# Performance work log

Measured on AMD Instinct MI355X. Metric: run time of the kernel, lower is better.

The kernel has to match this reference:

```python
"""Interleaved hybrid decoder trunk: 4 post-norm (DeepNorm) layers.

Layer i uses token mixer (i mod 2) alone:
  mixer 0 = Griffin/Hawk recurrent block with RG-LRU (causal conv4 + gated linear recurrence),
  mixer 1 = causal multi-scale pooling mixer (PoolFormer style, windows 2/4/8/16).
Every layer: x <- LN(alpha*x + mixer(x)); x <- LN(alpha*x + sqReLU_MLP(x));
             x <- x + (p[i] @ W_ple) * sigmoid(x @ W_gate + b_gate).

Inputs:  x (BATCH, SEQ, D_MODEL) f32, p (DEPTH, BATCH, SEQ, 256) f32, plus weights.
Output:  (BATCH, SEQ, D_MODEL).
"""
import jax, jax.numpy as jnp
from jax import lax

D_MODEL = 1024
BATCH = 8
SEQ = 4096
DEPTH = 4

N_MIXERS = 2
N_A = (DEPTH + 1) // 2
N_B = DEPTH // 2

D_RNN = 3 * D_MODEL // 2
LRU_HEADS = 12
LRU_BW = D_RNN // LRU_HEADS
CONV_WIDTH = 4
LRU_C = 8.0

D_POOL = D_MODEL
POOL_WINDOWS = (2, 4, 8, 16)
POOL_GROUPS = len(POOL_WINDOWS)
POOL_GW = D_POOL // POOL_GROUPS

D_FF = 4 * D_MODEL
PLE_DIM = 256
ALPHA = (2 * DEPTH) ** 0.25
BETA = (8 * DEPTH) ** (-0.25)
LN_EPS = 1e-5


def layer_norm(x, g, b):
    xf = x.astype(jnp.float32)
    mu = jnp.mean(xf, axis=-1, keepdims=True)
    var = jnp.mean(jnp.square(xf - mu), axis=-1, keepdims=True)
    y = (xf - mu) * lax.rsqrt(var + LN_EPS)
    return (y * g.astype(jnp.float32) + b.astype(jnp.float32)).astype(x.dtype)


def causal_depthwise_conv(u, w, b):
    s = u.shape[1]
    up = jnp.pad(u, ((0, 0), (CONV_WIDTH - 1, 0), (0, 0)))
    out = b
    for k in range(CONV_WIDTH):
        out = out + up[:, k:k + s] * w[k]
    return out


def _lin_rec_combine(left, right):
    a1, b1 = left
    a2, b2 = right
    return a1 * a2, a2 * b1 + b2


def rg_lru(u, wa, ba, wx, bx, lam):
    bsz, s, _ = u.shape
    uh = u.reshape(bsz, s, LRU_HEADS, LRU_BW)
    r = jax.nn.sigmoid(jnp.einsum('bshi,hij->bshj', uh, wa).reshape(bsz, s, D_RNN) + ba)
    ig = jax.nn.sigmoid(jnp.einsum('bshi,hij->bshj', uh, wx).reshape(bsz, s, D_RNN) + bx)
    log_a = -LRU_C * r.astype(jnp.float32) * jax.nn.softplus(-lam.astype(jnp.float32))
    a = jnp.exp(log_a)
    mult = jnp.sqrt(-jnp.expm1(2.0 * log_a))
    mult = mult.at[:, 0].set(1.0)
    bterm = mult * (ig * u).astype(jnp.float32)
    _, h = lax.associative_scan(_lin_rec_combine, (a, bterm), axis=1)
    return h.astype(u.dtype)


def recurrent_mixer(x, w_in, conv_w, conv_b, wa, ba, wx, bx, lam, w_out):
    proj = x @ w_in
    u, y = proj[..., :D_RNN], proj[..., D_RNN:]
    u = causal_depthwise_conv(u, conv_w, conv_b)
    h = rg_lru(u, wa, ba, wx, bx, lam)
    return (h * jax.nn.gelu(y)) @ w_out


def pooling_mixer(x, w_in, w_grp, b_grp, scale, w_out):
    u = x @ w_in
    s = u.shape[1]
    pos = jnp.arange(s, dtype=jnp.int32)
    outs = []
    for g, w in enumerate(POOL_WINDOWS):
        ug = u[..., g * POOL_GW:(g + 1) * POOL_GW].astype(jnp.float32)
        cs = jnp.cumsum(ug, axis=1)
        cs_prev = jnp.pad(cs, ((0, 0), (w, 0), (0, 0)))[:, :s]
        cnt = jnp.minimum(pos + 1, w).astype(jnp.float32)[None, :, None]
        outs.append((cs - cs_prev) / cnt - ug)
    z = jnp.stack(outs, axis=2).astype(u.dtype)
    z = jnp.einsum('bsgi,gij->bsgj', z, w_grp).reshape(u.shape) + b_grp
    return (z * scale) @ w_out


def sq_relu_mlp(x, w1, w2):
    h = jax.nn.relu(x @ w1)
    return (h * h) @ w2


def setup_inputs(seed: int = 0) -> dict:
    key = jax.random.key(seed)
    ks = jax.random.split(key, 26)
    f32 = jnp.float32

    def nrm(k, shape, scale):
        return jax.random.normal(k, shape, f32) * scale

    a_c = jax.random.uniform(ks[8], (N_A, D_RNN), f32, minval=0.9, maxval=0.999)
    a0 = a_c ** (1.0 / LRU_C)
    lam = jnp.log(a0) - jnp.log1p(-a0)
    return {
        "x": nrm(ks[0], (BATCH, SEQ, D_MODEL), 1.0),
        "p": nrm(ks[1], (DEPTH, BATCH, SEQ, PLE_DIM), 1.0),
        "lru_w_in": nrm(ks[2], (N_A, D_MODEL, 2 * D_RNN), D_MODEL ** -0.5),
        "lru_conv_w": nrm(ks[3], (N_A, CONV_WIDTH, D_RNN), CONV_WIDTH ** -0.5),
        "lru_conv_b": nrm(ks[4], (N_A, D_RNN), 0.01),
        "lru_wa": nrm(ks[5], (N_A, LRU_HEADS, LRU_BW, LRU_BW), LRU_BW ** -0.5),
        "lru_ba": nrm(ks[6], (N_A, D_RNN), 0.01),
        "lru_wx": nrm(ks[7], (N_A, LRU_HEADS, LRU_BW, LRU_BW), LRU_BW ** -0.5),
        "lru_bx": nrm(ks[9], (N_A, D_RNN), 0.01),
        "lru_lambda": lam,
        "lru_w_out": nrm(ks[10], (N_A, D_RNN, D_MODEL), BETA * D_RNN ** -0.5),
        "pool_w_in": nrm(ks[11], (N_B, D_MODEL, D_POOL), D_MODEL ** -0.5),
        "pool_w_grp": nrm(ks[12], (N_B, POOL_GROUPS, POOL_GW, POOL_GW), POOL_GW ** -0.5),
        "pool_b_grp": nrm(ks[13], (N_B, D_POOL), 0.01),
        "pool_scale": 1.0 + nrm(ks[14], (N_B, D_POOL), 0.1),
        "pool_w_out": nrm(ks[15], (N_B, D_POOL, D_MODEL), BETA * D_POOL ** -0.5),
        "ln_mix_g": 1.0 + nrm(ks[16], (DEPTH, D_MODEL), 0.05),
        "ln_mix_b": nrm(ks[17], (DEPTH, D_MODEL), 0.01),
        "mlp_w1": nrm(ks[18], (DEPTH, D_MODEL, D_FF), D_MODEL ** -0.5),
        "mlp_w2": nrm(ks[19], (DEPTH, D_FF, D_MODEL), BETA * D_FF ** -0.5),
        "ln_mlp_g": 1.0 + nrm(ks[20], (DEPTH, D_MODEL), 0.05),
        "ln_mlp_b": nrm(ks[21], (DEPTH, D_MODEL), 0.01),
        "ple_w": nrm(ks[22], (DEPTH, PLE_DIM, D_MODEL), PLE_DIM ** -0.5),
        "ple_gate_w": nrm(ks[23], (DEPTH, D_MODEL, D_MODEL), D_MODEL ** -0.5),
        "ple_gate_b": nrm(ks[24], (DEPTH, D_MODEL), 0.01),
    }


def reference(x, p, lru_w_in, lru_conv_w, lru_conv_b, lru_wa, lru_ba, lru_wx, lru_bx,
              lru_lambda, lru_w_out, pool_w_in, pool_w_grp, pool_b_grp, pool_scale,
              pool_w_out, ln_mix_g, ln_mix_b, mlp_w1, mlp_w2, ln_mlp_g, ln_mlp_b,
              ple_w, ple_gate_w, ple_gate_b):
    for i in range(DEPTH):
        slot = i // N_MIXERS
        if i % N_MIXERS == 0:
            m = recurrent_mixer(x, lru_w_in[slot], lru_conv_w[slot], lru_conv_b[slot],
                                lru_wa[slot], lru_ba[slot], lru_wx[slot], lru_bx[slot],
                                lru_lambda[slot], lru_w_out[slot])
        else:
            m = pooling_mixer(x, pool_w_in[slot], pool_w_grp[slot], pool_b_grp[slot],
                              pool_scale[slot], pool_w_out[slot])
        x = layer_norm(ALPHA * x + m, ln_mix_g[i], ln_mix_b[i])
        x = layer_norm(ALPHA * x + sq_relu_mlp(x, mlp_w1[i], mlp_w2[i]), ln_mlp_g[i], ln_mlp_b[i])
        gate = jax.nn.sigmoid(x @ ple_gate_w[i] + ple_gate_b[i])
        x = x + (p[i] @ ple_w[i]) * gate
    return x
```

## Files before the change

kernel.hip:

```cpp
#include <hip/hip_runtime.h>
#include <hip/hip_cooperative_groups.h>
#include <cstdio>
namespace cg = cooperative_groups;

#ifndef ONE_LAUNCH
#define ONE_LAUNCH 1
#endif

#define LAS __attribute__((address_space(3)))
typedef unsigned short bf16_t;
typedef short bf16x8 __attribute__((ext_vector_type(8)));
typedef float f32x4 __attribute__((ext_vector_type(4)));
typedef unsigned u32x4 __attribute__((ext_vector_type(4)));
typedef unsigned u32x2 __attribute__((ext_vector_type(2)));

constexpr int M_TOK = 32768, DM = 1024, DR = 1536, DFF = 4096, SEQ = 4096, PLE = 256;
constexpr float ALPHA_F = 1.681792830507429f;
constexpr float LN_EPS_F = 1e-5f;
constexpr int NTHR = 512;
constexpr int LDS_BYTES = 131072;

constexpr size_t MiB = 1024ull * 1024ull;
constexpr size_t OFF_WMIX = 0;
constexpr size_t OFF_WMLP = 12 * MiB;
constexpr size_t OFF_XB   = 32 * MiB;
constexpr size_t OFF_REG  = 96 * MiB;
constexpr size_t OFF_B1   = OFF_REG;
constexpr size_t OFF_B2   = OFF_REG + 96 * MiB;
constexpr size_t OFF_B3   = OFF_REG + 192 * MiB;
constexpr size_t OFF_B4   = OFF_REG + 288 * MiB;
constexpr size_t OFF_PB   = OFF_REG + 256 * MiB;
constexpr size_t OFF_SUMA = 480 * MiB;
constexpr size_t OFF_SUMH = 483 * MiB;
constexpr size_t OFF_NSP  = 486 * MiB;
constexpr size_t WA_IN = 0, WA_GT = 3145728, WA_OUT = 3932160;
constexpr size_t WB_IN = 0, WB_GT = 1048576, WB_OUT = 1310720;
constexpr size_t WM_W1 = 0, WM_W2 = 4194304, WM_PLE = 8388608, WM_PG = 8650752;

struct Args { const float* in[25]; float* out; unsigned char* ws; int ph_lo, ph_hi; };

__device__ __forceinline__ int tid_() { int t = threadIdx.x; asm volatile("" : "+v"(t)); return t; }
__device__ __forceinline__ int bid_() { int t = blockIdx.x; asm volatile("" : "+s"(t)); return t; }
__device__ __forceinline__ int gdim_() { int t = gridDim.x; asm volatile("" : "+s"(t)); return t; }
__device__ __forceinline__ unsigned cvt_pk_bf16(float lo, float hi) { unsigned r; asm volatile("v_cvt_pk_bf16_f32 %0, %1, %2" : "=v"(r) : "v"(lo), "v"(hi)); return r; }
__device__ __forceinline__ float bf_lo(unsigned w) { return __uint_as_float(w << 16); }
__device__ __forceinline__ float bf_hi(unsigned w) { return __uint_as_float(w & 0xffff0000u); }
__device__ __forceinline__ float fast_exp(float x) { return __builtin_amdgcn_exp2f(x * 1.4426950408889634f); }
__device__ __forceinline__ float sigmoidf_(float x) { return __builtin_amdgcn_rcpf(1.0f + __builtin_amdgcn_exp2f(-1.4426950408889634f * x)); }
__device__ __forceinline__ float gelu_tanh(float v) { const float in = v + 0.044715f * v * v * v; return v * __builtin_amdgcn_rcpf(1.0f + __builtin_amdgcn_exp2f(-2.302208198f * in)); }
__device__ __forceinline__ void unpack8(const u32x4 w, float (&f)[8]) {
    f[0] = bf_lo(w.x); f[1] = bf_hi(w.x); f[2] = bf_lo(w.y); f[3] = bf_hi(w.y); f[4] = bf_lo(w.z); f[5] = bf_hi(w.z); f[6] = bf_lo(w.w); f[7] = bf_hi(w.w); }
__device__ __forceinline__ u32x4 pack8(const float (&f)[8]) { u32x4 w; w.x = cvt_pk_bf16(f[0], f[1]); w.y = cvt_pk_bf16(f[2], f[3]); w.z = cvt_pk_bf16(f[4], f[5]); w.w = cvt_pk_bf16(f[6], f[7]); return w; }

namespace pg8 {
constexpr int BM = 256, BK = 64, HALF = 128, HTB = HALF * BK * 2, STAGE_BYTES = 8 * HTB, NXCD = 8, WGM = 8;
__device__ __forceinline__ int lds_byte(int r, int c) { const int st = (r >> 4) * 2 + (c >> 5), rr = r & 15, cc = c & 31, ob = rr * 64 + cc * 2; return st * 1024 + (ob ^ (((ob >> 9) & 1) << 5)); }
__device__ __forceinline__ void stage_rc(int b, int& R, int& C) { const int st = b / 1024, sb = b % 1024, swz = sb ^ (((sb >> 9) & 1) << 5); R = (st >> 1) * 16 + swz / 64; C = (st & 1) * 32 + (swz % 64) / 2; }
__device__ __forceinline__ int perm32(int rho) { const int n = rho >> 4, i = rho & 15; return 8 * (i >> 2) + 4 * n + (i & 3); }

struct Unit { int pm, pn; };
struct Gemm { const bf16_t* A; const bf16_t* Bt; int M, N, K, lda, a_shift, a_step; };

struct StaticOrder {
    int nM, nN, nwg, G, c;
    __device__ void init(int M, int N, int G_, int c_) { nM = M / BM; nN = N / BM; nwg = nM * nN; G = G_; c = c_; }
    __device__ bool next(int i, Unit& u) const {
        const long L = (long)i * G + c; if (L >= nwg) return false;
        int wgid = (int)L; { const int q = nwg / NXCD, r = nwg % NXCD, xcd = wgid % NXCD, off = wgid / NXCD; wgid = (xcd < r ? xcd * (q + 1) : r * (q + 1) + (xcd - r) * q) + off; }
        const int nig = WGM * nN, gid = wgid / nig, fm = gid * WGM, gsz = (nM - fm) < WGM ? (nM - fm) : WGM;
        u.pm = fm + ((wgid % nig) % gsz); u.pn = (wgid % nig) / gsz; return true;
    }
};

template <class Epi>
__device__ __forceinline__ void gemm_phase(LAS unsigned char* lds, const Gemm g, const StaticOrder& S, const Epi& E) {
    const int tid = tid_(), wid = __builtin_amdgcn_readfirstlane(tid >> 6), lane = tid & 63, wr = wid >> 2, wc = wid & 3, fr = lane & 15, fq = lane >> 4;
    const int K = g.K, nt = K / BK, lda = g.lda;
    unsigned voffA[2], voffB[2];
#pragma unroll
    for (int i = 0; i < 2; ++i) { int R, C; stage_rc(tid * 16 + i * 8192, R, C); const int Rb = (R & ~31) + perm32(R & 31);
        voffA[i] = (unsigned)(R * lda + C) * 2u; voffB[i] = (unsigned)(Rb * K + C) * 2u; }
    const size_t kstep = (size_t)(BK * 2);
    const size_t hstepA = (size_t)HALF * lda * 2, hstepB = (size_t)HALF * K * 2;
    const unsigned ldsw = (unsigned)wid * 1024u;
    const int aoff = lds_byte(wr * 64 + fr, fq * 8), boff = lds_byte(wc * 32 + fr, fq * 8);
#define PG8_SA(b, h) (((b) * 2 + (h)) * HTB)
#define PG8_SB(b, h) ((4 + (b) * 2 + (h)) * HTB)
#define PG8_STAGE(bufoff, gbase, voff) do { _Pragma("unroll") for (int _i = 0; _i < 2; ++_i) \
        __builtin_amdgcn_global_load_lds((const unsigned*)((const char*)(gbase) + (voff)[_i]), (LAS unsigned*)(lds + (bufoff) + ldsw + _i * 8192), 16, 0, 0); } while (0)
#define PG8_LDA(dst, b, h) do { _Pragma("unroll") for (int m = 0; m < 4; ++m) _Pragma("unroll") for (int k = 0; k < 2; ++k) dst[m][k] = *(const LAS bf16x8*)(lds + PG8_SA(b, h) + aoff + m * 2048 + k * 1024); } while (0)
#define PG8_LDB(dst, b, h) do { _Pragma("unroll") for (int n = 0; n < 2; ++n) _Pragma("unroll") for (int k = 0; k < 2; ++k) dst[n][k] = *(const LAS bf16x8*)(lds + PG8_SB(b, h) + boff + n * 2048 + k * 1024); } while (0)
#define PG8_MMA(ai, bj, At, Bt) do { __builtin_amdgcn_s_setprio(1); _Pragma("unroll") for (int m = 0; m < 4; ++m) _Pragma("unroll") for (int n = 0; n < 2; ++n) _Pragma("unroll") for (int k = 0; k < 2; ++k) \
        acc[ai][bj][m][n] = __builtin_amdgcn_mfma_f32_16x16x32_bf16(Bt[n][k], At[m][k], acc[ai][bj][m][n], 0, 0, 0); __builtin_amdgcn_s_setprio(0); } while (0)
#define PG8_WAIT_V(n) asm volatile("s_waitcnt vmcnt(" #n ")" ::: "memory")
#define PG8_WAIT_L(n) asm volatile("s_waitcnt lgkmcnt(" #n ")" ::: "memory")
#define PG8_BAR __builtin_amdgcn_s_barrier()
#define PG8_SCHED __builtin_amdgcn_sched_barrier(0)
#define PG8_UNITA(u) ((const char*)g.A + (size_t)(u).pm * 2 * hstepA + (size_t)(((u).pn >> g.a_shift) * g.a_step) * 2)
#define PG8_UNITB(u) ((const char*)g.Bt + (size_t)(u).pn * 2 * hstepB)
    Unit cur, nxt; int ui = 0;
    if (!S.next(0, cur)) return;
    float zf = 0.f; asm volatile("" : "+v"(zf));
    f32x4 acc[2][2][4][2];
#pragma unroll
    for (int a = 0; a < 2; ++a)
#pragma unroll
        for (int b = 0; b < 2; ++b)
#pragma unroll
            for (int m = 0; m < 4; ++m)
#pragma unroll
                for (int n = 0; n < 2; ++n) acc[a][b][m][n] = (f32x4){zf, zf, zf, zf};
    bf16x8 At[4][2], B0[2][2], B1[2][2];
    const char* cA = PG8_UNITA(cur); const char* cB = PG8_UNITB(cur);
    PG8_STAGE(PG8_SB(0, 0), cB, voffB); PG8_STAGE(PG8_SA(0, 0), cA, voffA); PG8_STAGE(PG8_SB(0, 1), cB + hstepB, voffB); PG8_STAGE(PG8_SA(0, 1), cA + hstepA, voffA);
    if (wr == 1) PG8_BAR;
    PG8_WAIT_V(4); PG8_BAR;
    PG8_STAGE(PG8_SB(1, 0), cB + kstep, voffB); PG8_STAGE(PG8_SA(1, 0), cA + kstep, voffA); PG8_STAGE(PG8_SB(1, 1), cB + hstepB + kstep, voffB);
    PG8_WAIT_V(6); PG8_BAR;
    for (;;) {
        const bool has_next = S.next(ui + 1, nxt);
        const char* nA = has_next ? PG8_UNITA(nxt) : cA; const char* nB = has_next ? PG8_UNITB(nxt) : cB;
        for (int t = 0; t < nt; t += 2) {
            const bool last = (t == nt - 2);
            const char* a1 = cA + (size_t)(t + 1) * kstep;
            const char* a2 = last ? nA : cA + (size_t)(t + 2) * kstep; const char* b2 = last ? nB : cB + (size_t)(t + 2) * kstep;
            const char* a3 = a2 + kstep; const char* b3 = b2 + kstep;
            PG8_LDB(B0, 0, 0); PG8_SCHED; PG8_LDA(At, 0, 0); PG8_STAGE(PG8_SA(1, 1), a1 + hstepA, voffA);
            PG8_WAIT_L(8); PG8_BAR; PG8_WAIT_L(0); PG8_MMA(0, 0, At, B0); PG8_BAR; PG8_SCHED;
            PG8_LDB(B1, 0, 1); PG8_STAGE(PG8_SB(0, 0), b2, voffB);
            PG8_BAR; PG8_WAIT_L(0); PG8_MMA(0, 1, At, B1); PG8_BAR;
            PG8_LDA(At, 0, 1); PG8_STAGE(PG8_SA(0, 0), a2, voffA);
            PG8_BAR; PG8_WAIT_L(0); PG8_MMA(1, 0, At, B0); PG8_BAR; PG8_SCHED;
            PG8_STAGE(PG8_SB(0, 1), b2 + hstepB, voffB);
            PG8_WAIT_V(6); PG8_BAR; PG8_MMA(1, 1, At, B1); PG8_BAR;
            PG8_LDB(B0, 1, 0); PG8_SCHED; PG8_LDA(At, 1, 0); PG8_STAGE(PG8_SA(0, 1), a2 + hstepA, voffA);
            PG8_WAIT_L(8); PG8_BAR; PG8_WAIT_L(0); PG8_MMA(0, 0, At, B0); PG8_BAR; PG8_SCHED;
            PG8_LDB(B1, 1, 1); PG8_STAGE(PG8_SB(1, 0), b3, voffB);
            PG8_BAR; PG8_WAIT_L(0); PG8_MMA(0, 1, At, B1); PG8_BAR;
            PG8_LDA(At, 1, 1); PG8_STAGE(PG8_SA(1, 0), a3, voffA);
            PG8_BAR; PG8_WAIT_L(0); PG8_MMA(1, 0, At, B0); PG8_BAR; PG8_SCHED;
            PG8_STAGE(PG8_SB(1, 1), b3 + hstepB, voffB);
            PG8_WAIT_V(6); PG8_BAR; PG8_MMA(1, 1, At, B1); PG8_BAR;
        }
        E(acc, cur, wr, wc, fr, fq);
        if (!has_next) break;
#pragma unroll
        for (int a = 0; a < 2; ++a)
#pragma unroll
            for (int b = 0; b < 2; ++b)
#pragma unroll
                for (int m = 0; m < 4; ++m)
#pragma unroll
                    for (int n = 0; n < 2; ++n) acc[a][b][m][n] = (f32x4){zf, zf, zf, zf};
        cur = nxt; cA = nA; cB = nB; ++ui;
    }
    PG8_WAIT_V(0);
    if (wr == 0) PG8_BAR;
    PG8_BAR;
#undef PG8_SA
#undef PG8_SB
#undef PG8_STAGE
#undef PG8_LDA
#undef PG8_LDB
#undef PG8_MMA
#undef PG8_WAIT_V
#undef PG8_WAIT_L
#undef PG8_BAR
#undef PG8_SCHED
#undef PG8_UNITA
#undef PG8_UNITB
}
}

typedef f32x4 AccT[2][2][4][2];

struct EpiG1 {
    bf16_t* U; int ldu; bf16_t* Y; int ldy; int nsplit;
    __device__ __forceinline__ void operator()(const AccT& acc, const pg8::Unit& u, int wr, int wc, int fr, int fq) const {
        const int row0 = u.pm * 256 + wr * 64 + fr;
        bf16_t* base; int ld, colt; bool act;
        if (u.pn < nsplit) { base = U; ld = ldu; colt = u.pn * 256; act = false; } else { base = Y; ld = ldy; colt = (u.pn - nsplit) * 256; act = true; }
        const int col0 = colt + wc * 32 + 8 * fq;
#pragma unroll
        for (int ai = 0; ai < 2; ++ai)
#pragma unroll
            for (int m = 0; m < 4; ++m) { bf16_t* rowp = base + (size_t)(row0 + ai * 128 + m * 16) * ld + col0;
#pragma unroll
                for (int bj = 0; bj < 2; ++bj) { f32x4 v0 = acc[ai][bj][m][0], v1 = acc[ai][bj][m][1];
                    if (act) {
#pragma unroll
                        for (int j = 0; j < 4; ++j) { v0[j] = gelu_tanh(v0[j]); v1[j] = gelu_tanh(v1[j]); } }
                    u32x4 w; w.x = cvt_pk_bf16(v0[0], v0[1]); w.y = cvt_pk_bf16(v0[2], v0[3]); w.z = cvt_pk_bf16(v1[0], v1[1]); w.w = cvt_pk_bf16(v1[2], v1[3]);
                    *(u32x4*)(rowp + bj * 128) = w; } }
    }
};
template <int ACT> struct EpiStore {
    bf16_t* O; int ldo; const float* bias; const float* scale;
    __device__ __forceinline__ void operator()(const AccT& acc, const pg8::Unit& u, int wr, int wc, int fr, int fq) const {
        const int row0 = u.pm * 256 + wr * 64 + fr, col0 = u.pn * 256 + wc * 32 + 8 * fq;
#pragma unroll
        for (int bj = 0; bj < 2; ++bj) {
            f32x4 bv[2], sv[2];
            if (ACT == 2) {
#pragma unroll
                for (int n = 0; n < 2; ++n) { bv[n] = *(const f32x4*)(bias + col0 + bj * 128 + 4 * n); sv[n] = *(const f32x4*)(scale + col0 + bj * 128 + 4 * n); } }
#pragma unroll
            for (int ai = 0; ai < 2; ++ai)
#pragma unroll
                for (int m = 0; m < 4; ++m) { bf16_t* rowp = O + (size_t)(row0 + ai * 128 + m * 16) * ldo + col0;
                    f32x4 v0 = acc[ai][bj][m][0], v1 = acc[ai][bj][m][1];
                    if (ACT == 1) {
#pragma unroll
                        for (int j = 0; j < 4; ++j) { const float a = fmaxf(v0[j], 0.f), b = fmaxf(v1[j], 0.f); v0[j] = a * a; v1[j] = b * b; } }
                    if (ACT == 2) { v0 = (v0 + bv[0]) * sv[0]; v1 = (v1 + bv[1]) * sv[1]; }
                    u32x4 w; w.x = cvt_pk_bf16(v0[0], v0[1]); w.y = cvt_pk_bf16(v0[2], v0[3]); w.z = cvt_pk_bf16(v1[0], v1[1]); w.w = cvt_pk_bf16(v1[2], v1[3]);
                    *(u32x4*)(rowp + bj * 128) = w; }
            __builtin_amdgcn_sched_barrier(0);
        }
    }
};
struct EpiResid {
    const float* xres; float* out;
    __device__ __forceinline__ void operator()(const AccT& acc, const pg8::Unit& u, int wr, int wc, int fr, int fq) const {
        const int row0 = u.pm * 256 + wr * 64 + fr, col0 = u.pn * 256 + wc * 32 + 8 * fq;
#pragma unroll
        for (int ai = 0; ai < 2; ++ai)
#pragma unroll
            for (int m = 0; m < 4; ++m) { const size_t ro = (size_t)(row0 + ai * 128 + m * 16) * DM + col0;
#pragma unroll
                for (int bj = 0; bj < 2; ++bj)
#pragma unroll
                    for (int n = 0; n < 2; ++n) { const f32x4 xv = *(const f32x4*)(xres + ro + bj * 128 + 4 * n);
                        *(f32x4*)(out + ro + bj * 128 + 4 * n) = acc[ai][bj][m][n] + ALPHA_F * xv; } }
    }
};
struct EpiGates {
    bf16_t* LA; bf16_t* BB; const bf16_t* UC; const float* ba; const float* bx; const float* nsp;
    __device__ __forceinline__ void operator()(const AccT& acc, const pg8::Unit& u, int wr, int wc, int fr, int fq) const {
        const int row0 = u.pm * 256 + wr * 64 + fr, ch0 = u.pn * 128 + wc * 32 + 8 * fq;
#pragma unroll
        for (int n = 0; n < 2; ++n) {
            const f32x4 bav = *(const f32x4*)(ba + ch0 + 4 * n), bxv = *(const f32x4*)(bx + ch0 + 4 * n), nsv = *(const f32x4*)(nsp + ch0 + 4 * n);
#pragma unroll
            for (int ai = 0; ai < 2; ++ai)
#pragma unroll
                for (int m = 0; m < 4; ++m) { const int row = row0 + ai * 128 + m * 16; const size_t ro = (size_t)row * DR + ch0 + 4 * n;
                    const bool t0 = (row & (SEQ - 1)) == 0;
                    const u32x2 ucw = *(const u32x2*)(UC + ro);
                    const float uc[4] = {bf_lo(ucw.x), bf_hi(ucw.x), bf_lo(ucw.y), bf_hi(ucw.y)};
                    float lo[4], bo[4];
#pragma unroll
                    for (int j = 0; j < 4; ++j) {
                        const float r = sigmoidf_(acc[ai][0][m][n][j] + bav[j]);
                        const float ig = sigmoidf_(acc[ai][1][m][n][j] + bxv[j]);
                        const float la = nsv[j] * r;
                        const float a2 = __builtin_amdgcn_exp2f(la * 2.8853900817779268f);
                        const float mult = t0 ? 1.0f : __builtin_amdgcn_sqrtf(fmaxf(1.0f - a2, 0.f));
                        lo[j] = la; bo[j] = mult * ig * uc[j]; }
                    u32x2 wl, wb; wl.x = cvt_pk_bf16(lo[0], lo[1]); wl.y = cvt_pk_bf16(lo[2], lo[3]); wb.x = cvt_pk_bf16(bo[0], bo[1]); wb.y = cvt_pk_bf16(bo[2], bo[3]);
                    *(u32x2*)(LA + ro) = wl; *(u32x2*)(BB + ro) = wb; }
            __builtin_amdgcn_sched_barrier(0);
        }
    }
};
struct EpiPle {
    float* X; const bf16_t* T; const float* bg; bf16_t* XIN;
    __device__ __forceinline__ void operator()(const AccT& acc, const pg8::Unit& u, int wr, int wc, int fr, int fq) const {
        const int row0 = u.pm * 256 + wr * 64 + fr, col0 = u.pn * 256 + wc * 32 + 8 * fq;
        f32x4 bv[2][2];
#pragma unroll
        for (int bj = 0; bj < 2; ++bj)
#pragma unroll
            for (int n = 0; n < 2; ++n) bv[bj][n] = *(const f32x4*)(bg + col0 + bj * 128 + 4 * n);
#pragma unroll
        for (int ai = 0; ai < 2; ++ai)
#pragma unroll
            for (int m = 0; m < 4; ++m) { const size_t ro = (size_t)(row0 + ai * 128 + m * 16) * DM + col0;
#pragma unroll
                for (int bj = 0; bj < 2; ++bj) {
                    const u32x4 tw = *(const u32x4*)(T + ro + bj * 128); float tv[8]; unpack8(tw, tv);
                    const f32x4 x0 = *(const f32x4*)(X + ro + bj * 128), x1 = *(const f32x4*)(X + ro + bj * 128 + 4);
                    f32x4 o0, o1;
#pragma unroll
                    for (int j = 0; j < 4; ++j) { o0[j] = x0[j] + tv[j] * sigmoidf_(acc[ai][bj][m][0][j] + bv[bj][0][j]); o1[j] = x1[j] + tv[4 + j] * sigmoidf_(acc[ai][bj][m][1][j] + bv[bj][1][j]); }
                    *(f32x4*)(X + ro + bj * 128) = o0; *(f32x4*)(X + ro + bj * 128 + 4) = o1;
                    u32x4 w; w.x = cvt_pk_bf16(o0[0], o0[1]); w.y = cvt_pk_bf16(o0[2], o0[3]); w.z = cvt_pk_bf16(o1[0], o1[1]); w.w = cvt_pk_bf16(o1[2], o1[3]);
                    *(u32x4*)(XIN + ro + bj * 128) = w; } }
    }
};

__device__ __forceinline__ void tc_mat(LAS unsigned char* lds, const float* src, int K, int N, int ld_src, bf16_t* dst, int ld_dst, int& base) {
    LAS float* s = (LAS float*)lds;
    const int G = gdim_(), tid = tid_();
    const int tn = N >> 6, ntiles = (K >> 6) * tn;
    int t0 = ((int)bid_() - base) % G; if (t0 < 0) t0 += G;
    for (int t = t0; t < ntiles; t += G) {
        const int k0 = (t / tn) << 6, n0 = (t % tn) << 6;
#pragma unroll
        for (int j = 0; j < 8; ++j) { const int idx = j * NTHR + tid, kk = idx >> 6, nn = idx & 63; s[kk * 65 + nn] = src[(size_t)(k0 + kk) * ld_src + n0 + nn]; }
        __syncthreads();
        { const int n = tid >> 3, kg = tid & 7; float v[8];
#pragma unroll
          for (int i = 0; i < 8; ++i) v[i] = s[(kg * 8 + i) * 65 + n];
          *(u32x4*)(dst + (size_t)(n0 + n) * ld_dst + k0 + kg * 8) = pack8(v); }
        __syncthreads();
    }
    base += ntiles;
}

typedef const float* cfp;
typedef const __attribute__((address_space(4))) unsigned char* kptr_t;
__device__ __forceinline__ const float* kin(kptr_t kp, int i) { return *(const __attribute__((address_space(4))) cfp*)(kp + 8 * i); }
__device__ __forceinline__ float* kout(kptr_t kp) { return *(float* const __attribute__((address_space(4)))*)(kp + 200); }
__device__ __forceinline__ unsigned char* kws(kptr_t kp) { return *(unsigned char* const __attribute__((address_space(4)))*)(kp + 208); }

__device__ __forceinline__ void conv_wmix(LAS unsigned char* lds, kptr_t kp, int layer, bf16_t* wmix) {
    int base = 0; const int slot = layer >> 1;
    if (!(layer & 1)) {
        tc_mat(lds, kin(kp, 2) + (size_t)slot * 1024 * 3072, 1024, 3072, 3072, wmix + WA_IN, 1024, base);
        const float* wa = kin(kp, 5); const float* wx = kin(kp, 7);
#pragma unroll 1
        for (int h = 0; h < 12; ++h) {
            tc_mat(lds, wa + (size_t)(slot * 12 + h) * 16384, 128, 128, 128, wmix + WA_GT + (size_t)(h * 256) * 256 + (h & 1) * 128, 256, base);
            tc_mat(lds, wx + (size_t)(slot * 12 + h) * 16384, 128, 128, 128, wmix + WA_GT + (size_t)(h * 256 + 128) * 256 + (h & 1) * 128, 256, base);
        }
        tc_mat(lds, kin(kp, 10) + (size_t)slot * 1536 * 1024, 1536, 1024, 1024, wmix + WA_OUT, 1536, base);
        unsigned zu = 0u; asm volatile("" : "+v"(zu));
        for (int it = bid_() * NTHR + tid_(); it < 12 * 256 * 16; it += gdim_() * NTHR) {
            const int seg = it & 15, rr = it >> 4, h = rr >> 8;
            *(u32x4*)(wmix + WA_GT + (size_t)rr * 256 + ((h & 1) ^ 1) * 128 + seg * 8) = (u32x4){zu, zu, zu, zu};
        }
    } else {
        tc_mat(lds, kin(kp, 11) + (size_t)slot * 1024 * 1024, 1024, 1024, 1024, wmix + WB_IN, 1024, base);
        const float* wg = kin(kp, 12);
#pragma unroll 1
        for (int g = 0; g < 4; ++g) tc_mat(lds, wg + (size_t)(slot * 4 + g) * 65536, 256, 256, 256, wmix + WB_GT + (size_t)g * 65536, 256, base);
        tc_mat(lds, kin(kp, 15) + (size_t)slot * 1024 * 1024, 1024, 1024, 1024, wmix + WB_OUT, 1024, base);
    }
}
__device__ __forceinline__ void conv_wmlp(LAS unsigned char* lds, kptr_t kp, int layer, bf16_t* wmlp) {
    int base = 0;
    tc_mat(lds, kin(kp, 18) + (size_t)layer * 1024 * 4096, 1024, 4096, 4096, wmlp + WM_W1, 1024, base);
    tc_mat(lds, kin(kp, 19) + (size_t)layer * 4096 * 1024, 4096, 1024, 1024, wmlp + WM_W2, 4096, base);
    tc_mat(lds, kin(kp, 22) + (size_t)layer * 256 * 1024, 256, 1024, 1024, wmlp + WM_PLE, 256, base);
    tc_mat(lds, kin(kp, 23) + (size_t)layer * 1024 * 1024, 1024, 1024, 1024, wmlp + WM_PG, 1024, base);
}
__device__ __forceinline__ void cvt_rows(const float* src, bf16_t* dst, size_t n8) {
    const size_t nthr = (size_t)gdim_() * NTHR;
    for (size_t i = (size_t)bid_() * NTHR + tid_(); i < n8; i += nthr) {
        const f32x4 a = *(const f32x4*)(src + i * 8), b = *(const f32x4*)(src + i * 8 + 4);
        u32x4 w; w.x = cvt_pk_bf16(a[0], a[1]); w.y = cvt_pk_bf16(a[2], a[3]); w.z = cvt_pk_bf16(b[0], b[1]); w.w = cvt_pk_bf16(b[2], b[3]);
        *(u32x4*)(dst + i * 8) = w;
    }
}
__device__ __forceinline__ void ln_rows(float* X, bf16_t* XB, const float* gam, const float* bet) {
    const int tid = tid_(), lane = tid & 63, wave = tid >> 6;
    f32x4 gv[4], bv[4];
#pragma unroll
    for (int k = 0; k < 4; ++k) { gv[k] = *(const f32x4*)(gam + k * 256 + lane * 4); bv[k] = *(const f32x4*)(bet + k * 256 + lane * 4); }
    for (int row = bid_() * 8 + wave; row < M_TOK; row += gdim_() * 8) {
        float* xr = X + (size_t)row * DM + lane * 4;
        f32x4 v[4];
#pragma unroll
        for (int k = 0; k < 4; ++k) v[k] = *(const f32x4*)(xr + k * 256);
        float s = 0.f;
#pragma unroll
        for (int k = 0; k < 4; ++k) s += (v[k][0] + v[k][1]) + (v[k][2] + v[k][3]);
#pragma unroll
        for (int o = 32; o >= 1; o >>= 1) s += __int_as_float(__builtin_amdgcn_ds_bpermute((lane ^ o) << 2, __float_as_int(s)));
        const float mean = s * (1.0f / 1024.0f);
        float q = 0.f;
#pragma unroll
        for (int k = 0; k < 4; ++k) { const f32x4 d = v[k] - mean; q += (d[0] * d[0] + d[1] * d[1]) + (d[2] * d[2] + d[3] * d[3]); }
#pragma unroll
        for (int o = 32; o >= 1; o >>= 1) q += __int_as_float(__builtin_amdgcn_ds_bpermute((lane ^ o) << 2, __float_as_int(q)));
        const float rstd = __builtin_amdgcn_rsqf(q * (1.0f / 1024.0f) + LN_EPS_F);
        bf16_t* xb = XB + (size_t)row * DM + lane * 4;
#pragma unroll
        for (int k = 0; k < 4; ++k) { const f32x4 y = (v[k] - mean) * rstd * gv[k] + bv[k];
            *(f32x4*)(xr + k * 256) = y;
            u32x2 w; w.x = cvt_pk_bf16(y[0], y[1]); w.y = cvt_pk_bf16(y[2], y[3]); *(u32x2*)(xb + k * 256) = w; }
    }
}
__device__ __forceinline__ void conv_phase(const bf16_t* U, bf16_t* UC, const float* cw, const float* cb) {
    const int nthr = gdim_() * NTHR;
    for (int item = bid_() * NTHR + tid_(); item < (M_TOK / 16) * 192; item += nthr) {
        const int rb = item / 192, cgp = item - rb * 192, c0 = cgp * 8, r0 = rb * 16;
        float w[4][8], bb[8];
#pragma unroll
        for (int k = 0; k < 4; ++k) { const f32x4 a = *(const f32x4*)(cw + k * DR + c0), b = *(const f32x4*)(cw + k * DR + c0 + 4);
#pragma unroll
            for (int j = 0; j < 4; ++j) { w[k][j] = a[j]; w[k][4 + j] = b[j]; } }
        { const f32x4 a = *(const f32x4*)(cb + c0), b = *(const f32x4*)(cb + c0 + 4);
#pragma unroll
          for (int j = 0; j < 4; ++j) { bb[j] = a[j]; bb[4 + j] = b[j]; } }
        float p1[8], p2[8], p3[8];
        const bf16_t* up = U + (size_t)r0 * DR + c0;
        if ((r0 & (SEQ - 1)) == 0) {
#pragma unroll
            for (int e = 0; e < 8; ++e) { p1[e] = 0.f; p2[e] = 0.f; p3[e] = 0.f; }
        } else {
            unpack8(*(const u32x4*)(up - DR), p1); unpack8(*(const u32x4*)(up - 2 * DR), p2); unpack8(*(const u32x4*)(up - 3 * DR), p3);
        }
        bf16_t* op = UC + (size_t)r0 * DR + c0;
#pragma unroll
        for (int i = 0; i < 16; ++i) {
            float cur[8], o[8]; unpack8(*(const u32x4*)(up + (size_t)i * DR), cur);
#pragma unroll
            for (int e = 0; e < 8; ++e) { o[e] = bb[e] + w[0][e] * p3[e] + w[1][e] * p2[e] + w[2][e] * p1[e] + w[3][e] * cur[e]; p3[e] = p2[e]; p2[e] = p1[e]; p1[e] = cur[e]; }
            *(u32x4*)(op + (size_t)i * DR) = pack8(o);
        }
    }
}
__device__ __forceinline__ void scan1_phase(const bf16_t* LA, const bf16_t* BB, float* SA, float* SH) {
    const int nthr = gdim_() * NTHR;
    for (int item = bid_() * NTHR + tid_(); item < 512 * 192; item += nthr) {
        const int bj = item / 192, cv = item - bj * 192;
        const bf16_t* pl = LA + (size_t)bj * 64 * DR + cv * 8; const bf16_t* pb = BB + (size_t)bj * 64 * DR + cv * 8;
        float A[8], h[8];
#pragma unroll
        for (int e = 0; e < 8; ++e) { A[e] = 1.f; h[e] = 0.f; }
#pragma unroll 4
        for (int i = 0; i < 64; ++i) {
            float la[8], b[8]; unpack8(*(const u32x4*)(pl + (size_t)i * DR), la); unpack8(*(const u32x4*)(pb + (size_t)i * DR), b);
#pragma unroll
            for (int e = 0; e < 8; ++e) { const float a = fast_exp(la[e]); A[e] *= a; h[e] = a * h[e] + b[e]; }
        }
        float* sa = SA + (size_t)bj * DR + cv * 8; float* sh = SH + (size_t)bj * DR + cv * 8;
        *(f32x4*)sa = (f32x4){A[0], A[1], A[2], A[3]}; *(f32x4*)(sa + 4) = (f32x4){A[4], A[5], A[6], A[7]};
        *(f32x4*)sh = (f32x4){h[0], h[1], h[2], h[3]}; *(f32x4*)(sh + 4) = (f32x4){h[4], h[5], h[6], h[7]};
    }
}
__device__ __forceinline__ void scan3_phase(const bf16_t* LA, const bf16_t* BB, const float* SA, const float* SH, bf16_t* YG) {
    const int nthr = gdim_() * NTHR;
    for (int item = bid_() * NTHR + tid_(); item < 512 * 192; item += nthr) {
        const int bj = item / 192, cv = item - bj * 192, j = bj & 63, b0 = bj - j;
        float h[8];
#pragma unroll
        for (int e = 0; e < 8; ++e) h[e] = 0.f;
#pragma unroll 4
        for (int i = 0; i < j; ++i) {
            const float* sa = SA + (size_t)(b0 + i) * DR + cv * 8; const float* sh = SH + (size_t)(b0 + i) * DR + cv * 8;
            const f32x4 a0 = *(const f32x4*)sa, a1 = *(const f32x4*)(sa + 4), h0 = *(const f32x4*)sh, h1 = *(const f32x4*)(sh + 4);
#pragma unroll
            for (int e = 0; e < 4; ++e) { h[e] = a0[e] * h[e] + h0[e]; h[4 + e] = a1[e] * h[4 + e] + h1[e]; }
        }
        const bf16_t* pl = LA + (size_t)bj * 64 * DR + cv * 8; const bf16_t* pb = BB + (size_t)bj * 64 * DR + cv * 8; bf16_t* py = YG + (size_t)bj * 64 * DR + cv * 8;
#pragma unroll 4
        for (int i = 0; i < 64; ++i) {
            float la[8], b[8], y[8], o[8]; unpack8(*(const u32x4*)(pl + (size_t)i * DR), la); unpack8(*(const u32x4*)(pb + (size_t)i * DR), b); unpack8(*(const u32x4*)(py + (size_t)i * DR), y);
#pragma unroll
            for (int e = 0; e < 8; ++e) { const float a = fast_exp(la[e]); h[e] = a * h[e] + b[e]; o[e] = h[e] * y[e]; }
            *(u32x4*)(py + (size_t)i * DR) = pack8(o);
        }
    }
}
__device__ __forceinline__ void pool_phase(const bf16_t* U, bf16_t* Z) {
    const int nthr = gdim_() * NTHR;
    for (int item = bid_() * NTHR + tid_(); item < (M_TOK / 32) * 128; item += nthr) {
        const int rb = item >> 7, cgp = item & 127, c0 = cgp * 8, w = 2 << (cgp >> 5), r0 = rb * 32, t0 = r0 & (SEQ - 1);
        const bf16_t* up = U + (size_t)r0 * DM + c0; bf16_t* zp = Z + (size_t)r0 * DM + c0;
        float sum[8];
#pragma unroll
        for (int e = 0; e < 8; ++e) sum[e] = 0.f;
        if (t0 != 0) for (int k = 1; k <= w; ++k) { float v[8]; unpack8(*(const u32x4*)(up - (size_t)k * DM), v);
#pragma unroll
            for (int e = 0; e < 8; ++e) sum[e] += v[e]; }
#pragma unroll 4
        for (int i = 0; i < 32; ++i) {
            const int t = t0 + i; float cur[8], o[8]; unpack8(*(const u32x4*)(up + (size_t)i * DM), cur);
#pragma unroll
            for (int e = 0; e < 8; ++e) sum[e] += cur[e];
            if (t >= w) { float old[8]; unpack8(*(const u32x4*)(up + (size_t)(i - w) * DM), old);
#pragma unroll
                for (int e = 0; e < 8; ++e) sum[e] -= old[e]; }
            const int cnt = (t + 1 < w) ? (t + 1) : w; const float rc = 1.0f / (float)cnt;
#pragma unroll
            for (int e = 0; e < 8; ++e) o[e] = sum[e] * rc - cur[e];
            *(u32x4*)(zp + (size_t)i * DM) = pack8(o);
        }
    }
}

__global__ void __launch_bounds__(NTHR, 2) mk_fwd(Args args) {
    extern __shared__ __attribute__((aligned(16))) unsigned char shm[];
    LAS unsigned char* lds = (LAS unsigned char*)shm;
    cg::grid_group grid = cg::this_grid();
    const int lo = args.ph_lo, hi = args.ph_hi;
    const kptr_t kp0 = (kptr_t)__builtin_amdgcn_kernarg_segment_ptr();
    int ph = 0;
#define RUN (ph >= lo && ph < hi)
#define SEAM do { if (ph >= lo && ph + 1 < hi) grid.sync(); ++ph; } while (0)
#define PH_SETUP kptr_t kp = kp0; asm volatile("" : "+s"(kp)); unsigned char* const ws = kws(kp); const int G = gdim_(), bid = bid_(); (void)G; (void)bid;
#define WSP(T, off) ((T*)(ws + (off)))

    if (RUN) {
        PH_SETUP
        cvt_rows(kin(kp, 0), WSP(bf16_t, OFF_B3), (size_t)M_TOK * DM / 8);
        conv_wmix(lds, kp, 0, WSP(bf16_t, OFF_WMIX));
        if (bid == 0) { const float* lam = kin(kp, 9); float* nsp = WSP(float, OFF_NSP); for (int i = tid_(); i < 2 * DR; i += NTHR) nsp[i] = -8.0f * log1pf(expf(-lam[i])); }
    }
    SEAM;
#pragma unroll 1
    for (int layer = 0; layer < 4; ++layer) {
        const bool isA = !(layer & 1); const int slot = layer >> 1;
        if (RUN) {
            PH_SETUP
            pg8::Gemm g{WSP(bf16_t, OFF_B3), WSP(bf16_t, OFF_WMIX), M_TOK, isA ? 2 * DR : DM, DM, DM, 0, 0};
            pg8::StaticOrder S; S.init(g.M, g.N, G, bid);
            EpiG1 E{WSP(bf16_t, OFF_B1), isA ? DR : DM, WSP(bf16_t, OFF_B2), DR, isA ? 6 : 4};
            pg8::gemm_phase(lds, g, S, E);
        }
        SEAM;
        if (isA) {
            if (RUN) {
                PH_SETUP
                conv_phase(WSP(bf16_t, OFF_B1), WSP(bf16_t, OFF_B3), kin(kp, 3) + (size_t)slot * 4 * DR, kin(kp, 4) + (size_t)slot * DR);
                conv_wmlp(lds, kp, layer, WSP(bf16_t, OFF_WMLP));
            }
            SEAM;
            if (RUN) {
                PH_SETUP
                pg8::Gemm g{WSP(bf16_t, OFF_B3), WSP(bf16_t, OFF_WMIX) + WA_GT, M_TOK, 12 * 256, 256, DR, 1, 256};
                pg8::StaticOrder S; S.init(g.M, g.N, G, bid);
                EpiGates E{WSP(bf16_t, OFF_B1), WSP(bf16_t, OFF_B4), WSP(bf16_t, OFF_B3), kin(kp, 6) + (size_t)slot * DR, kin(kp, 8) + (size_t)slot * DR, WSP(float, OFF_NSP) + (size_t)slot * DR};
                pg8::gemm_phase(lds, g, S, E);
            }
            SEAM;
            if (RUN) { PH_SETUP scan1_phase(WSP(bf16_t, OFF_B1), WSP(bf16_t, OFF_B4), WSP(float, OFF_SUMA), WSP(float, OFF_SUMH)); }
            SEAM;
            if (RUN) { PH_SETUP scan3_phase(WSP(bf16_t, OFF_B1), WSP(bf16_t, OFF_B4), WSP(float, OFF_SUMA), WSP(float, OFF_SUMH), WSP(bf16_t, OFF_B2)); }
            SEAM;
        } else {
            if (RUN) {
                PH_SETUP
                pool_phase(WSP(bf16_t, OFF_B1), WSP(bf16_t, OFF_B2));
                conv_wmlp(lds, kp, layer, WSP(bf16_t, OFF_WMLP));
            }
            SEAM;
            if (RUN) {
                PH_SETUP
                pg8::Gemm g{WSP(bf16_t, OFF_B2), WSP(bf16_t, OFF_WMIX) + WB_GT, M_TOK, DM, 256, DM, 0, 256};
                pg8::StaticOrder S; S.init(g.M, g.N, G, bid);
                EpiStore<2> E{WSP(bf16_t, OFF_B3), DM, kin(kp, 13) + (size_t)slot * DM, kin(kp, 14) + (size_t)slot * DM};
                pg8::gemm_phase(lds, g, S, E);
            }
            SEAM;
        }
        if (RUN) {
            PH_SETUP
            float* const X = kout(kp);
            pg8::Gemm g{isA ? WSP(bf16_t, OFF_B2) : WSP(bf16_t, OFF_B3), WSP(bf16_t, OFF_WMIX) + (isA ? WA_OUT : WB_OUT), M_TOK, DM, isA ? DR : DM, isA ? DR : DM, 0, 0};
            pg8::StaticOrder S; S.init(g.M, g.N, G, bid);
            EpiResid E{layer == 0 ? kin(kp, 0) : (const float*)X, X};
            pg8::gemm_phase(lds, g, S, E);
        }
        SEAM;
        if (RUN) {
            PH_SETUP
            ln_rows(kout(kp), WSP(bf16_t, OFF_XB), kin(kp, 16) + (size_t)layer * DM, kin(kp, 17) + (size_t)layer * DM);
            cvt_rows(kin(kp, 1) + (size_t)layer * M_TOK * PLE, WSP(bf16_t, OFF_PB), (size_t)M_TOK * PLE / 8);
        }
        SEAM;
        if (RUN) {
            PH_SETUP
            pg8::Gemm g{WSP(bf16_t, OFF_XB), WSP(bf16_t, OFF_WMLP) + WM_W1, M_TOK, DFF, DM, DM, 0, 0};
            pg8::StaticOrder S; S.init(g.M, g.N, G, bid);
            EpiStore<1> E{WSP(bf16_t, OFF_B1), DFF, nullptr, nullptr};
            pg8::gemm_phase(lds, g, S, E);
        }
        SEAM;
        if (RUN) {
            PH_SETUP
            float* const X = kout(kp);
            pg8::Gemm g{WSP(bf16_t, OFF_B1), WSP(bf16_t, OFF_WMLP) + WM_W2, M_TOK, DM, DFF, DFF, 0, 0};
            pg8::StaticOrder S; S.init(g.M, g.N, G, bid);
            EpiResid E{(const float*)X, X};
            pg8::gemm_phase(lds, g, S, E);
        }
        SEAM;
        if (RUN) {
            PH_SETUP
            ln_rows(kout(kp), WSP(bf16_t, OFF_XB), kin(kp, 20) + (size_t)layer * DM, kin(kp, 21) + (size_t)layer * DM);
            if (layer < 3) conv_wmix(lds, kp, layer + 1, WSP(bf16_t, OFF_WMIX));
        }
        SEAM;
        if (RUN) {
            {
                PH_SETUP
                pg8::Gemm g{WSP(bf16_t, OFF_PB), WSP(bf16_t, OFF_WMLP) + WM_PLE, M_TOK, DM, PLE, PLE, 0, 0};
                pg8::StaticOrder S; S.init(g.M, g.N, G, bid);
                EpiStore<0> E{WSP(bf16_t, OFF_B1), DM, nullptr, nullptr};
                pg8::gemm_phase(lds, g, S, E);
            }
            {
                PH_SETUP
                pg8::Gemm g{WSP(bf16_t, OFF_XB), WSP(bf16_t, OFF_WMLP) + WM_PG, M_TOK, DM, DM, DM, 0, 0};
                pg8::StaticOrder S; S.init(g.M, g.N, G, bid);
                EpiPle E{kout(kp), WSP(bf16_t, OFF_B1), kin(kp, 24) + (size_t)layer * DM, WSP(bf16_t, OFF_B3)};
                pg8::gemm_phase(lds, g, S, E);
            }
        }
        SEAM;
    }
#undef RUN
#undef SEAM
#undef PH_SETUP
#undef WSP
}

constexpr int N_PHASES = 1 + 2 * (11 + 9);

extern "C" void kernel_launch(void* const* d_in, const int* in_sizes, int n_in, void* d_out, int out_size, void* d_ws, size_t ws_size, hipStream_t stream) {
    static int grid = 0;
    if (grid == 0) {
        int dev = 0, cus = 0, per_cu = 0;
        hipGetDevice(&dev);
        hipDeviceGetAttribute(&cus, hipDeviceAttributeMultiprocessorCount, dev);
        if (hipFuncSetAttribute((const void*)mk_fwd, hipFuncAttributeMaxDynamicSharedMemorySize, LDS_BYTES) != hipSuccess) fprintf(stderr, "kernel_launch: hipFuncSetAttribute failed\n");
        if (hipOccupancyMaxActiveBlocksPerMultiprocessor(&per_cu, (const void*)mk_fwd, NTHR, LDS_BYTES) != hipSuccess || per_cu < 1) fprintf(stderr, "kernel_launch: occupancy query says %d blocks per CU\n", per_cu);
        (void)hipGetLastError();
        grid = cus > 0 ? cus : 256;
    }
    Args a{};
    for (int i = 0; i < 25; ++i) a.in[i] = (const float*)d_in[i];
    a.out = (float*)d_out; a.ws = (unsigned char*)d_ws;
    void* params[] = {&a};
#if ONE_LAUNCH
    a.ph_lo = 0; a.ph_hi = N_PHASES;
    hipError_t e = hipLaunchCooperativeKernel((const void*)mk_fwd, dim3(grid), dim3(NTHR), params, LDS_BYTES, stream);
    if (e != hipSuccess) fprintf(stderr, "kernel_launch: cooperative launch failed: %s (grid %d)\n", hipGetErrorString(e), grid);
#else
    for (int p = 0; p < N_PHASES; ++p) {
        a.ph_lo = p; a.ph_hi = p + 1;
        hipError_t e = hipLaunchCooperativeKernel((const void*)mk_fwd, dim3(grid), dim3(NTHR), params, LDS_BYTES, stream);
        if (e != hipSuccess) { fprintf(stderr, "kernel_launch: launch %d failed: %s (grid %d)\n", p, hipGetErrorString(e), grid); break; }
    }
#endif
}
```

Before: 6.294 ms.

## Replace cooperative grid.sync with hierarchical per-XCD atomic barrier

Swaps most grid-wide syncs between phases for a two-level barrier. Blocks first gather per XCD through counters in workspace, then one leader per XCD joins a top-level counter. The first seam still uses grid.sync, which also makes sure the per-XCD arrival counts posted at kernel start are complete. The aim is to cut cross-die atomic traffic and the latency of the ~40 grid barriers. In exchange it adds a memset launch per call, a spin timeout escape hatch, and correctness risk in fence ordering.

```diff
diff --git a/kernel.hip b/kernel.hip
--- a/kernel.hip
+++ b/kernel.hip
@@ -18,7 +18,8 @@
 constexpr float ALPHA_F = 1.681792830507429f;
 constexpr float LN_EPS_F = 1e-5f;
 constexpr int NTHR = 512;
-constexpr int LDS_BYTES = 131072;
+constexpr int LDS_STAGE = 131072;
+constexpr int LDS_BYTES = LDS_STAGE + 64;
 
 constexpr size_t MiB = 1024ull * 1024ull;
 constexpr size_t OFF_WMIX = 0;
@@ -33,6 +34,7 @@
 constexpr size_t OFF_SUMA = 480 * MiB;
 constexpr size_t OFF_SUMH = 483 * MiB;
 constexpr size_t OFF_NSP  = 486 * MiB;
+constexpr size_t OFF_BAR  = 487 * MiB;
 constexpr size_t WA_IN = 0, WA_GT = 3145728, WA_OUT = 3932160;
 constexpr size_t WB_IN = 0, WB_GT = 1048576, WB_OUT = 1310720;
 constexpr size_t WM_W1 = 0, WM_W2 = 4194304, WM_PLE = 8388608, WM_PG = 8650752;
@@ -482,15 +484,81 @@
     }
 }
 
+
+#define XB_TMO      128
+#define XB_XCNT(j)  (256  + 64 * (j))
+#define XB_XSUB(j)  (1280 + 64 * (j))
+#define XB_XGEN(j)  (2304 + 64 * (j))
+#define XB_TOP      3328
+#define XB_TOPGEN   3392
+#define XCD_BAR_WORDS 3456
+#define XB_SPIN_CAP (1u << 20)
+__device__ __forceinline__ unsigned xb_ld(unsigned* p)              { return __hip_atomic_load(p, __ATOMIC_RELAXED, __HIP_MEMORY_SCOPE_AGENT); }
+__device__ __forceinline__ unsigned xb_add(unsigned* p, unsigned v) { return __hip_atomic_fetch_add(p, v, __ATOMIC_RELAXED, __HIP_MEMORY_SCOPE_AGENT); }
+__device__ __forceinline__ unsigned xb_xcc_id() { return (unsigned)__builtin_amdgcn_s_getreg((3 << 11) | 20) & 0xFu; }
+#define XB_SPIN(cond, bar) do { unsigned _sp = 0; while (cond) { __builtin_amdgcn_s_sleep(1); \
+    if ((++_sp & 255u) == 0u) { if (xb_ld(&(bar)[XB_TMO])) break; if (_sp > XB_SPIN_CAP) { atomicAdd(&(bar)[XB_TMO], 1u); break; } } } } while (0)
+struct XcdBarrier { unsigned* bar; unsigned x; volatile LAS unsigned* st; };
+__device__ __forceinline__ XcdBarrier xcd_barrier_post(unsigned* bar, volatile LAS unsigned* st) {
+    XcdBarrier b; b.bar = bar; b.x = xb_xcc_id(); b.st = st;
+    if (threadIdx.x == 0) (void)xb_add(&bar[XB_XCNT(b.x)], 1u);
+    return b;
+}
+__device__ __forceinline__ void xcd_barrier_complete(unsigned* bar, unsigned x, unsigned& nloc, unsigned& nx) {
+    const unsigned G = gridDim.x * gridDim.y * gridDim.z;
+    unsigned sum, cnt, mine, sp = 0u;
+    for (;;) {
+        sum = 0u; cnt = 0u; mine = 0u;
+#pragma unroll
+        for (unsigned j = 0; j < 16; ++j) { const unsigned c = xb_ld(&bar[XB_XCNT(j)]); sum += c; cnt += (c > 0u) ? 1u : 0u; mine = (j == x) ? c : mine; }
+        if (sum == G) break;
+        __builtin_amdgcn_s_sleep(1);
+        if ((++sp & 255u) == 0u) { if (xb_ld(&bar[XB_TMO])) break; if (sp > XB_SPIN_CAP) { atomicAdd(&bar[XB_TMO], 1u); break; } }
+    }
+    nloc = mine > 0u ? mine : 1u; nx = cnt > 0u ? cnt : 1u;
+}
+__device__ __forceinline__ void xcd_barrier(const XcdBarrier& b) {
+    asm volatile("s_waitcnt vmcnt(0)" ::: "memory");
+    __syncthreads();
+    if (threadIdx.x == 0) {
+        unsigned* bar = b.bar;
+        __builtin_amdgcn_s_waitcnt(0);
+        unsigned nloc = b.st[0], nx = b.st[1];
+        if (nloc == 0u) { xcd_barrier_complete(bar, b.x, nloc, nx); b.st[0] = nloc; b.st[1] = nx; }
+        const unsigned old = xb_add(&bar[XB_XSUB(b.x)], 1u);
+        const unsigned gen = old / nloc;
+        if (old + 1u == (gen + 1u) * nloc) {
+            __builtin_amdgcn_fence(__ATOMIC_RELEASE, "agent");
+            asm volatile("s_waitcnt vmcnt(0)" ::: "memory");
+            const unsigned og = xb_add(&bar[XB_TOP], 1u);
+            const unsigned tg = og / nx;
+            if (og + 1u == (tg + 1u) * nx) xb_add(&bar[XB_TOPGEN], 1u);
+            else XB_SPIN(xb_ld(&bar[XB_TOPGEN]) == tg, bar);
+            __builtin_amdgcn_fence(__ATOMIC_ACQUIRE, "agent");
+            xb_add(&bar[XB_XGEN(b.x)], 1u);
+            asm volatile("s_waitcnt vmcnt(0)" ::: "memory");
+        } else {
+            XB_SPIN(xb_ld(&bar[XB_XGEN(b.x)]) == gen, bar);
+            __builtin_amdgcn_fence(__ATOMIC_ACQUIRE, "agent");
+            asm volatile("s_waitcnt vmcnt(0)" ::: "memory");
+        }
+    }
+    __syncthreads();
+}
+
 __global__ void __launch_bounds__(NTHR, 2) mk_fwd(Args args) {
     extern __shared__ __attribute__((aligned(16))) unsigned char shm[];
     LAS unsigned char* lds = (LAS unsigned char*)shm;
     cg::grid_group grid = cg::this_grid();
     const int lo = args.ph_lo, hi = args.ph_hi;
     const kptr_t kp0 = (kptr_t)__builtin_amdgcn_kernarg_segment_ptr();
+    volatile LAS unsigned* xst = (volatile LAS unsigned*)(lds + LDS_STAGE);
+    if (threadIdx.x < 16) xst[threadIdx.x] = 0u;
+    __syncthreads();
+    const XcdBarrier xb = xcd_barrier_post((unsigned*)(kws(kp0) + OFF_BAR), xst);
     int ph = 0;
 #define RUN (ph >= lo && ph < hi)
-#define SEAM do { if (ph >= lo && ph + 1 < hi) grid.sync(); ++ph; } while (0)
+#define SEAM do { if (ph >= lo && ph + 1 < hi) { if (ph == lo) grid.sync(); else xcd_barrier(xb); } ++ph; } while (0)
 #define PH_SETUP kptr_t kp = kp0; asm volatile("" : "+s"(kp)); unsigned char* const ws = kws(kp); const int G = gdim_(), bid = bid_(); (void)G; (void)bid;
 #define WSP(T, off) ((T*)(ws + (off)))
 
@@ -622,6 +690,7 @@
         (void)hipGetLastError();
         grid = cus > 0 ? cus : 256;
     }
+    if (hipMemsetAsync((unsigned char*)d_ws + OFF_BAR, 0, XCD_BAR_WORDS * sizeof(unsigned), stream) != hipSuccess) fprintf(stderr, "kernel_launch: memset of the barrier words failed\n");
     Args a{};
     for (int i = 0; i < 25; ++i) a.in[i] = (const float*)d_in[i];
     a.out = (float*)d_out; a.ws = (unsigned char*)d_ws;
```

Measured after the change: 5.622 ms. -10.7%, faster.
